# Kernel tuning notes

Measured on AMD Instinct MI355X. Metric: run time of the kernel, lower is better.

The kernel has to match this reference:

```python
"""Hybrid bidirectional encoder block with parallel head groups (Hymba-style).

Per layer l (DEPTH layers, weights stacked on a leading DEPTH axis):
  x = x + 1/2 * SwiGLU_1(RMSNorm(x))                        (macaron half-step FFN)
  u = RMSNorm(x) @ W_in        columns: [c_q | c_kv | k_rope | hyena v, x1, x2]
  a = MLA(c_q, c_kv, k_rope)   (B, S, 8*64)  bidirectional multi-head latent attention
  h = Hyena-2(v, x1, x2)       (B, S, 512)   bidirectional implicit long convolutions
  x = x + (per-head RMSNorm(concat(a, h)) * g) @ W_out      (16 head groups of 64)
  x = x + 1/2 * SwiGLU_2(RMSNorm(x))                        (macaron half-step FFN)
Output: RMSNorm(x).
Inputs: x (BATCH, SEQ, D_MODEL) float32 plus per-layer weights. Output (BATCH, SEQ, D_MODEL).
"""
import math
import jax, jax.numpy as jnp
from jax import lax

D_MODEL = 1024
BATCH = 8
SEQ = 4096
DEPTH = 1

MIX_WIDTH = D_MODEL
HEAD_GROUP_DIM = 64
MLA_HEADS = 8
MLA_NOPE_DIM = 64
MLA_ROPE_DIM = 32
MLA_V_DIM = HEAD_GROUP_DIM
MLA_Q_RANK = 256
MLA_KV_RANK = 128
ROPE_THETA = 10000.0
Q_BLOCK = 128
HYENA_CHANNELS = MIX_WIDTH - MLA_HEADS * MLA_V_DIM
HYENA_GROUPS = HYENA_CHANNELS // HEAD_GROUP_DIM
HYENA_ORDER = 2
SHORT_CONV = 3
FILTER_BANDS = 16
FILTER_EMB = 2 * FILTER_BANDS + 1
FILTER_HIDDEN = 64
DECAY_TARGET = 1e-2
FAST_DECAY_PCT = 0.3
SLOW_DECAY_PCT = 1.5
MAX_DECAY = math.log(DECAY_TARGET) / FAST_DECAY_PCT
MIN_DECAY = math.log(DECAY_TARGET) / SLOW_DECAY_PCT
N_GROUPS = MLA_HEADS + HYENA_GROUPS
IN_COLS = MLA_Q_RANK + MLA_KV_RANK + MLA_ROPE_DIM + (HYENA_ORDER + 1) * HYENA_CHANNELS
IN_SPLITS = (MLA_Q_RANK, MLA_Q_RANK + MLA_KV_RANK, MLA_Q_RANK + MLA_KV_RANK + MLA_ROPE_DIM)
FFN_HIDDEN = 2816
FFN_RES = 0.5
EPS = 1e-6


def rmsnorm(x, g):
    xf = x.astype(jnp.float32)
    y = xf * lax.rsqrt(jnp.mean(xf * xf, axis=-1, keepdims=True) + EPS)
    return y.astype(x.dtype) * g


def swiglu(x, w_gate, w_up, w_down):
    return (jax.nn.silu(x @ w_gate) * (x @ w_up)) @ w_down


def rope_tables(seq):
    inv = 1.0 / (ROPE_THETA ** (jnp.arange(0, MLA_ROPE_DIM, 2, dtype=jnp.float32) / MLA_ROPE_DIM))
    ang = jnp.arange(seq, dtype=jnp.float32)[:, None] * inv[None, :]
    return jnp.cos(ang), jnp.sin(ang)


def apply_rope(x, cos, sin):
    half = x.shape[-1] // 2
    x1, x2 = x[..., :half], x[..., half:]
    cos = cos.astype(x.dtype)
    sin = sin.astype(x.dtype)
    return jnp.concatenate([x1 * cos - x2 * sin, x1 * sin + x2 * cos], axis=-1)


def mla(c_q, c_kv, k_rope, q_norm_g, w_uq, kv_norm_g, w_ukv):
    """Bidirectional MLA. c_q (B,S,Q_RANK), c_kv (B,S,KV_RANK), k_rope (B,S,ROPE)."""
    B, S, _ = c_q.shape
    q = (rmsnorm(c_q, q_norm_g) @ w_uq).reshape(B, S, MLA_HEADS, MLA_NOPE_DIM + MLA_ROPE_DIM)
    kv = (rmsnorm(c_kv, kv_norm_g) @ w_ukv).reshape(B, S, MLA_HEADS, MLA_NOPE_DIM + MLA_V_DIM)
    q_nope, q_pe = q[..., :MLA_NOPE_DIM], q[..., MLA_NOPE_DIM:]
    k_nope, v = kv[..., :MLA_NOPE_DIM], kv[..., MLA_NOPE_DIM:]
    cos, sin = rope_tables(S)
    q_pe = apply_rope(q_pe, cos[:, None, :], sin[:, None, :])
    k_pe = apply_rope(k_rope, cos, sin)
    scale = (MLA_NOPE_DIM + MLA_ROPE_DIM) ** -0.5
    q = jnp.concatenate([q_nope, q_pe], axis=-1) * scale
    k = jnp.concatenate([k_nope, jnp.broadcast_to(k_pe[:, :, None, :], (B, S, MLA_HEADS, MLA_ROPE_DIM))], axis=-1)
    n_blk = S // Q_BLOCK
    q_blocks = q.reshape(B, n_blk, Q_BLOCK, MLA_HEADS, q.shape[-1]).transpose(1, 0, 2, 3, 4)

    def attend(qb):
        s = jnp.einsum('bqhd,bkhd->bhqk', qb, k).astype(jnp.float32)
        p = jax.nn.softmax(s, axis=-1).astype(v.dtype)
        return jnp.einsum('bhqk,bkhd->bqhd', p, v)

    out = lax.map(attend, q_blocks)
    return out.transpose(1, 0, 2, 3, 4).reshape(B, S, MLA_HEADS * MLA_V_DIM)


def short_conv(u, w, b):
    """Centred depthwise conv of width SHORT_CONV. u (B,S,C), w (SHORT_CONV,C)."""
    S = u.shape[1]
    pad = SHORT_CONV // 2
    up = jnp.pad(u, ((0, 0), (pad, SHORT_CONV - 1 - pad), (0, 0)))
    y = b
    for tap in range(SHORT_CONV):
        y = y + up[:, tap:tap + S] * w[tap]
    return y


def hyena_filters(L, w1, b1, w2, b2, w3, freq):
    """Implicit bidirectional filters; returns rfft of length-2L kernels, (L+1, ORDER, C)."""
    f32 = jnp.float32
    pos = jnp.arange(L, dtype=f32)
    t = pos / max(L - 1, 1)
    bands = jnp.linspace(1e-4, FILTER_BANDS - 1, FILTER_BANDS, dtype=f32)
    ang = (2.0 * math.pi * pos / L)[:, None] * bands[None, :]
    z = jnp.concatenate([t[:, None], jnp.cos(ang), -jnp.sin(ang)], axis=-1)
    fr = freq.astype(f32)
    h = jnp.sin(fr * (z @ w1.astype(f32) + b1.astype(f32)))
    h = jnp.sin(fr * (h @ w2.astype(f32) + b2.astype(f32)))
    h = h @ w3.astype(f32)
    deltas = jnp.abs(jnp.linspace(MIN_DECAY, MAX_DECAY, HYENA_CHANNELS, dtype=f32))
    decay = jnp.exp(-t[:, None] * deltas[None, :])
    h = h.reshape(L, HYENA_ORDER, 2, HYENA_CHANNELS) * decay[:, None, None, :]
    h_fwd, h_bwd = h[:, :, 0], h[:, :, 1]
    k = jnp.concatenate([h_fwd, jnp.zeros((1, HYENA_ORDER, HYENA_CHANNELS), f32), h_bwd[:0:-1]], axis=0)
    k = k / jnp.sum(jnp.abs(k), axis=0, keepdims=True)
    return jnp.fft.rfft(k, axis=0)


def fftconv(u, k_f, d):
    """Bidirectional linear convolution via zero-padded FFT plus skip. u (B,L,C)."""
    L = u.shape[1]
    uf32 = u.astype(jnp.float32)
    u_f = jnp.fft.rfft(uf32, n=2 * L, axis=1)
    y = jnp.fft.irfft(u_f * k_f[None], n=2 * L, axis=1)[:, :L]
    return (y + uf32 * d.astype(jnp.float32)).astype(u.dtype)


def hyena(u, conv_w, conv_b, w1, b1, w2, b2, w3, freq, d_skip):
    """Order-2 Hyena: z1 = v, z2 = x1 * (h1 * z1), y = x2 * (h2 * z2)."""
    L = u.shape[1]
    u = short_conv(u, conv_w, conv_b)
    v, x1, x2 = jnp.split(u, HYENA_ORDER + 1, axis=-1)
    k_f = hyena_filters(L, w1, b1, w2, b2, w3, freq)
    z = fftconv(v, k_f[:, 0], d_skip[0]) * x1
    z = fftconv(z, k_f[:, 1], d_skip[1]) * x2
    return z


def setup_inputs(seed: int = 0) -> dict:
    key = jax.random.key(seed)
    ks = iter(jax.random.split(key, 40))

    def nrm(shape, scale):
        return jax.random.normal(next(ks), shape, jnp.float32) * scale

    def gain(shape):
        return 1.0 + nrm(shape, 0.02)

    L_ = DEPTH
    return {
        'x': nrm((BATCH, SEQ, D_MODEL), 1.0),
        'ffn1_norm_g': gain((L_, D_MODEL)),
        'ffn1_w_gate': nrm((L_, D_MODEL, FFN_HIDDEN), D_MODEL ** -0.5),
        'ffn1_w_up': nrm((L_, D_MODEL, FFN_HIDDEN), D_MODEL ** -0.5),
        'ffn1_w_down': nrm((L_, FFN_HIDDEN, D_MODEL), FFN_HIDDEN ** -0.5),
        'mix_norm_g': gain((L_, D_MODEL)),
        'w_in': nrm((L_, D_MODEL, IN_COLS), D_MODEL ** -0.5),
        'q_norm_g': gain((L_, MLA_Q_RANK)),
        'w_uq': nrm((L_, MLA_Q_RANK, MLA_HEADS * (MLA_NOPE_DIM + MLA_ROPE_DIM)), MLA_Q_RANK ** -0.5),
        'kv_norm_g': gain((L_, MLA_KV_RANK)),
        'w_ukv': nrm((L_, MLA_KV_RANK, MLA_HEADS * (MLA_NOPE_DIM + MLA_V_DIM)), MLA_KV_RANK ** -0.5),
        'hyena_conv_w': nrm((L_, SHORT_CONV, (HYENA_ORDER + 1) * HYENA_CHANNELS), SHORT_CONV ** -0.5),
        'hyena_conv_b': nrm((L_, (HYENA_ORDER + 1) * HYENA_CHANNELS), 0.01),
        'filt_w1': nrm((L_, FILTER_EMB, FILTER_HIDDEN), FILTER_EMB ** -0.5),
        'filt_b1': nrm((L_, FILTER_HIDDEN), 0.01),
        'filt_w2': nrm((L_, FILTER_HIDDEN, FILTER_HIDDEN), FILTER_HIDDEN ** -0.5),
        'filt_b2': nrm((L_, FILTER_HIDDEN), 0.01),
        'filt_w3': nrm((L_, FILTER_HIDDEN, HYENA_ORDER * 2 * HYENA_CHANNELS), FILTER_HIDDEN ** -0.5),
        'filt_freq': gain((L_, FILTER_HIDDEN)),
        'hyena_d': nrm((L_, HYENA_ORDER, HYENA_CHANNELS), 0.1),
        'head_norm_g': gain((L_, MIX_WIDTH)),
        'w_out': nrm((L_, MIX_WIDTH, D_MODEL), MIX_WIDTH ** -0.5),
        'ffn2_norm_g': gain((L_, D_MODEL)),
        'ffn2_w_gate': nrm((L_, D_MODEL, FFN_HIDDEN), D_MODEL ** -0.5),
        'ffn2_w_up': nrm((L_, D_MODEL, FFN_HIDDEN), D_MODEL ** -0.5),
        'ffn2_w_down': nrm((L_, FFN_HIDDEN, D_MODEL), FFN_HIDDEN ** -0.5),
        'final_norm_g': gain((D_MODEL,)),
    }


def reference(x, ffn1_norm_g, ffn1_w_gate, ffn1_w_up, ffn1_w_down, mix_norm_g, w_in,
              q_norm_g, w_uq, kv_norm_g, w_ukv, hyena_conv_w, hyena_conv_b,
              filt_w1, filt_b1, filt_w2, filt_b2, filt_w3, filt_freq, hyena_d,
              head_norm_g, w_out, ffn2_norm_g, ffn2_w_gate, ffn2_w_up, ffn2_w_down,
              final_norm_g):
    B, S, _ = x.shape
    for l in range(DEPTH):
        x = x + FFN_RES * swiglu(rmsnorm(x, ffn1_norm_g[l]), ffn1_w_gate[l], ffn1_w_up[l], ffn1_w_down[l])
        u = rmsnorm(x, mix_norm_g[l]) @ w_in[l]
        c_q, c_kv, k_rope, u_hy = jnp.split(u, IN_SPLITS, axis=-1)
        a = mla(c_q, c_kv, k_rope, q_norm_g[l], w_uq[l], kv_norm_g[l], w_ukv[l])
        h = hyena(u_hy, hyena_conv_w[l], hyena_conv_b[l], filt_w1[l], filt_b1[l],
                  filt_w2[l], filt_b2[l], filt_w3[l], filt_freq[l], hyena_d[l])
        mix = jnp.concatenate([a, h], axis=-1).reshape(B, S, N_GROUPS, HEAD_GROUP_DIM)
        mix = rmsnorm(mix, head_norm_g[l].reshape(N_GROUPS, HEAD_GROUP_DIM)).reshape(B, S, MIX_WIDTH)
        x = x + mix @ w_out[l]
        x = x + FFN_RES * swiglu(rmsnorm(x, ffn2_norm_g[l]), ffn2_w_gate[l], ffn2_w_up[l], ffn2_w_down[l])
    return rmsnorm(x, final_norm_g)
```

## Files before the change

### kernel.hip

```cpp
#include <hip/hip_runtime.h>
#include <hip/hip_cooperative_groups.h>
#include <cstdio>
namespace cg = cooperative_groups;
namespace pg8 {
#define PG8_LAS __attribute__((address_space(3)))
typedef unsigned short bf16_t;
typedef short bf16x8 __attribute__((ext_vector_type(8)));
typedef float f32x4 __attribute__((ext_vector_type(4)));
typedef unsigned u32x4 __attribute__((ext_vector_type(4)));
constexpr int BM = 256, BK = 64, HALF = 128, HTB = HALF * BK * 2  , STAGE_BYTES = 8 * HTB, NXCD = 8, WGM = 8;

__host__ __device__ __forceinline__ int lds_byte(int r, int c) { const int st = (r >> 4) * 2 + (c >> 5), rr = r & 15, cc = c & 31, ob = rr * 64 + cc * 2; return st * 1024 + (ob ^ (((ob >> 9) & 1) << 5)); }
__host__ __device__ __forceinline__ void stage_rc(int b, int& R, int& C) { const int st = b / 1024, sb = b % 1024, swz = sb ^ (((sb >> 9) & 1) << 5); R = (st >> 1) * 16 + swz / 64; C = (st & 1) * 32 + (swz % 64) / 2; }
__host__ __device__ __forceinline__ int perm32(int rho) { const int n = rho >> 4, i = rho & 15; return 8 * (i >> 2) + 4 * n + (i & 3); }

struct Unit { int pm, pn; };
struct Gemm { const bf16_t* A; const bf16_t* Bt; int M, N, K; };

struct StaticOrder {
    int nM, nN, nwg, G, c;
    __host__ __device__ void init(int M, int N, int G_, int c_) { nM = M / BM; nN = N / BM; nwg = nM * nN; G = G_; c = c_; }
    __host__ __device__ bool next(int i, Unit& u) const {
        const long L = (long)i * G + c; if (L >= nwg) return false;
        int wgid = (int)L; { const int q = nwg / NXCD, r = nwg % NXCD, xcd = wgid % NXCD, off = wgid / NXCD; wgid = (xcd < r ? xcd * (q + 1) : r * (q + 1) + (xcd - r) * q) + off; }
        const int nig = WGM * nN, gid = wgid / nig, fm = gid * WGM, gsz = (nM - fm) < WGM ? (nM - fm) : WGM;
        u.pm = fm + ((wgid % nig) % gsz); u.pn = (wgid % nig) / gsz; return true;
    }
    __device__ __forceinline__ void a_ready(const Unit&) const {}
    __device__ __forceinline__ void done(const Unit&) const {}
};
typedef unsigned u32x2 __attribute__((ext_vector_type(2)));
typedef __bf16 bf16x2_t __attribute__((ext_vector_type(2)));
typedef float f32x2_t __attribute__((ext_vector_type(2)));
__device__ __forceinline__ unsigned pk2(float lo, float hi) { f32x2_t v = {lo, hi}; bf16x2_t b = __builtin_convertvector(v, bf16x2_t); return __builtin_bit_cast(unsigned, b); }
__device__ __forceinline__ float silu_mul(float g, float u) { return g * __builtin_amdgcn_rcpf(1.0f + __expf(-g)) * u; }
struct EpiSwiGLU {
    static constexpr bool PERM = true, AFTER_DRAIN = false;
    bf16_t* H; int ldh;
    __device__ __forceinline__ void operator()(const f32x4 (&acc)[2][2][4][2], const Unit& u, int wr, int wc, int fr, int fq) const {
        const int row0 = u.pm * BM + wr * 64 + fr, col0 = u.pn * HALF + wc * 32 + 8 * fq;
#pragma unroll
        for (int ai = 0; ai < 2; ++ai)
#pragma unroll
            for (int m = 0; m < 4; ++m) { bf16_t* rowp = H + (size_t)(row0 + ai * HALF + m * 16) * ldh + col0;
                const f32x4 g0 = acc[ai][0][m][0], g1 = acc[ai][0][m][1], u0 = acc[ai][1][m][0], u1 = acc[ai][1][m][1];
                u32x4 w; w.x = pk2(silu_mul(g0[0], u0[0]), silu_mul(g0[1], u0[1])); w.y = pk2(silu_mul(g0[2], u0[2]), silu_mul(g0[3], u0[3]));
                w.z = pk2(silu_mul(g1[0], u1[0]), silu_mul(g1[1], u1[1])); w.w = pk2(silu_mul(g1[2], u1[2]), silu_mul(g1[3], u1[3]));
                *(u32x4*)rowp = w; }
    }
};
struct EpiResid {
    static constexpr bool PERM = false, AFTER_DRAIN = false;
    const float* base; float* out; int ldc; float alpha;
    __device__ __forceinline__ void operator()(const f32x4 (&acc)[2][2][4][2], const Unit& u, int wr, int wc, int fr, int fq) const {
        const int row0 = u.pm * BM + wr * 64 + fr, col0 = u.pn * BM + wc * 32 + 4 * fq;
#pragma unroll
        for (int ai = 0; ai < 2; ++ai)
#pragma unroll
            for (int m = 0; m < 4; ++m) { const size_t off = (size_t)(row0 + ai * HALF + m * 16) * ldc + col0;
#pragma unroll
                for (int bj = 0; bj < 2; ++bj)
#pragma unroll
                    for (int n = 0; n < 2; ++n) { const size_t o = off + bj * HALF + n * 16; const f32x4 b = *(const f32x4*)(base + o); *(f32x4*)(out + o) = b + alpha * acc[ai][bj][m][n]; }
                asm volatile("" ::: "memory"); }
    }
};
struct EpiF32 {
    static constexpr bool PERM = false, AFTER_DRAIN = false;
    float* C; int ldc;
    __device__ __forceinline__ void operator()(const f32x4 (&acc)[2][2][4][2], const Unit& u, int wr, int wc, int fr, int fq) const {
        const int row0 = u.pm * BM + wr * 64 + fr, col0 = u.pn * BM + wc * 32 + 4 * fq;
#pragma unroll
        for (int ai = 0; ai < 2; ++ai)
#pragma unroll
            for (int m = 0; m < 4; ++m) { float* rowp = C + (size_t)(row0 + ai * HALF + m * 16) * ldc + col0;
#pragma unroll
                for (int bj = 0; bj < 2; ++bj)
#pragma unroll
                    for (int n = 0; n < 2; ++n) *(f32x4*)(rowp + bj * HALF + n * 16) = acc[ai][bj][m][n]; }
    }
};
struct EpiBf16P {
    static constexpr bool PERM = true, AFTER_DRAIN = false;
    bf16_t* O; size_t ldc;
    __device__ __forceinline__ void operator()(const f32x4 (&acc)[2][2][4][2], const Unit& u, int wr, int wc, int fr, int fq) const {
        const int row0 = u.pm * BM + wr * 64 + fr, col0 = u.pn * BM + wc * 32 + 8 * fq;
#pragma unroll
        for (int ai = 0; ai < 2; ++ai)
#pragma unroll
            for (int m = 0; m < 4; ++m) { bf16_t* rowp = O + (size_t)(row0 + ai * HALF + m * 16) * ldc + col0;
#pragma unroll
                for (int bj = 0; bj < 2; ++bj) { const f32x4 v0 = acc[ai][bj][m][0], v1 = acc[ai][bj][m][1];
                    u32x4 w; w.x = pk2(v0[0], v0[1]); w.y = pk2(v0[2], v0[3]); w.z = pk2(v1[0], v1[1]); w.w = pk2(v1[2], v1[3]);
                    *(u32x4*)(rowp + bj * HALF) = w; } }
    }
};
struct EpiQ {
    static constexpr bool PERM = false, AFTER_DRAIN = false;
    bf16_t* Q; const f32x2_t* tab; float scale;
    __device__ __forceinline__ void operator()(const f32x4 (&acc)[2][2][4][2], const Unit& u, int wr, int wc, int fr, int fq) const {
        const int row0 = u.pm * BM + wr * 64 + fr, colb = u.pn * BM + wc * 32;
#pragma unroll
        for (int ai = 0; ai < 2; ++ai)
#pragma unroll
            for (int m = 0; m < 4; ++m) { const int row = row0 + ai * HALF + m * 16, pos = row & 4095;
#pragma unroll
                for (int bj = 0; bj < 2; ++bj) { const int cgp = colb + bj * HALF; const bool pe = ((cgp >> 5) % 3) == 2;
                    f32x4 a = acc[ai][bj][m][0], b = acc[ai][bj][m][1];
                    if (pe) {
#pragma unroll
                        for (int e = 0; e < 4; ++e) { const f32x2_t cs = tab[pos * 16 + 4 * fq + e]; const float x1 = a[e], x2 = b[e]; a[e] = x1 * cs.x - x2 * cs.y; b[e] = x1 * cs.y + x2 * cs.x; } }
                    a = a * scale; b = b * scale;
                    bf16_t* qp = Q + (size_t)row * 768 + cgp + 4 * fq;
                    u32x2 w0; w0.x = pk2(a[0], a[1]); w0.y = pk2(a[2], a[3]); *(u32x2*)qp = w0;
                    u32x2 w1; w1.x = pk2(b[0], b[1]); w1.y = pk2(b[2], b[3]); *(u32x2*)(qp + 16) = w1;
                    asm volatile("" ::: "memory"); } }
    }
// ... 188 lines not shown
#pragma unroll
            for (int pp = 0; pp < 16; ++pp) acc[pp] += h2[pp * 64 + i] * w; }
        const int o = q >> 10, dir = (q >> 9) & 1, c = q & 511; const float delta = dmin + (float)c * ((dmax - dmin) / 511.0f);
        float sabs = 0.f;
#pragma unroll
        for (int pp = 0; pp < 16; ++pp) { const int t = pb * 16 + pp; const float v = acc[pp] * __expf(-((float)t / 4095.0f) * delta); acc[pp] = v; if (!(dir == 1 && t == 0)) sabs += fabsf(v); }
        float* dst = FILT + ((size_t)((o * 2 + dir) * 512 + c)) * 4096 + pb * 16;
#pragma unroll
        for (int k = 0; k < 4; ++k) *(f32x4*)(dst + 4 * k) = (f32x4){acc[4 * k], acc[4 * k + 1], acc[4 * k + 2], acc[4 * k + 3]};
        atomicAdd(&NORM[o * 512 + c], sabs); }
    __syncthreads();
}

constexpr int KL_STRIDE = 208, VL_STRIDE = 144, KL_BYTES = 64 * KL_STRIDE, VL_BYTES = 64 * VL_STRIDE, ATT_BUF = KL_BYTES + VL_BYTES;
__device__ __forceinline__ bf16x8 pack8(const f32x16& x, int s) {
    u32x4 p; p.x = pk2(x[8 * s], x[8 * s + 1]); p.y = pk2(x[8 * s + 2], x[8 * s + 3]); p.z = pk2(x[8 * s + 4], x[8 * s + 5]); p.w = pk2(x[8 * s + 6], x[8 * s + 7]);
    return __builtin_bit_cast(bf16x8, p);
}
__device__ __forceinline__ void attn_unit(const Params& p, LAS unsigned char* lds, int unit, int tid, int lane, int wave) {
    const int bh = unit >> 4, qb = unit & 15, b = bh >> 3, h = bh & 7, r = lane & 31, hh = lane >> 5;
    const float* Q = (const float*)(p.ws + WS_Q); const bf16_t* KN = (const bf16_t*)(p.ws + WS_KN); const bf16_t* KPE = (const bf16_t*)(p.ws + WS_KPE); const bf16_t* VT = (const bf16_t*)(p.ws + WS_VT);
    bf16_t* MIXN = (bf16_t*)(p.ws + WS_MIXN);
    const size_t tok0 = (size_t)b * SEQ, qrow = tok0 + qb * 256 + wave * 32 + r;
    bf16x8 qf[6];
    { const float QS = 0.14724352f;
      const float* qp = Q + qrow * 768 + 96 * h + 8 * hh;
#pragma unroll
      for (int ks = 0; ks < 4; ++ks) { const f32x4 a = *(const f32x4*)(qp + 16 * ks), b = *(const f32x4*)(qp + 16 * ks + 4);
          u32x4 w; w.x = pk2(a.x * QS, a.y * QS); w.y = pk2(a.z * QS, a.w * QS); w.z = pk2(b.x * QS, b.y * QS); w.w = pk2(b.z * QS, b.w * QS); qf[ks] = __builtin_bit_cast(bf16x8, w); }
      const f32x2_t* tab = (const f32x2_t*)(p.ws + WS_ROPE) + (size_t)((int)(qrow & 4095)) * 16 + 8 * hh;
      float x1[8], x2[8];
      { const f32x4 a = *(const f32x4*)(qp + 64), b = *(const f32x4*)(qp + 68), c = *(const f32x4*)(qp + 80), d = *(const f32x4*)(qp + 84);
        x1[0] = a.x; x1[1] = a.y; x1[2] = a.z; x1[3] = a.w; x1[4] = b.x; x1[5] = b.y; x1[6] = b.z; x1[7] = b.w;
        x2[0] = c.x; x2[1] = c.y; x2[2] = c.z; x2[3] = c.w; x2[4] = d.x; x2[5] = d.y; x2[6] = d.z; x2[7] = d.w; }
      float y1[8], y2[8];
#pragma unroll
      for (int j = 0; j < 8; ++j) { const f32x2_t cs = tab[j]; y1[j] = (x1[j] * cs.x - x2[j] * cs.y) * QS; y2[j] = (x1[j] * cs.y + x2[j] * cs.x) * QS; }
      u32x4 w; w.x = pk2(y1[0], y1[1]); w.y = pk2(y1[2], y1[3]); w.z = pk2(y1[4], y1[5]); w.w = pk2(y1[6], y1[7]); qf[4] = __builtin_bit_cast(bf16x8, w);
      w.x = pk2(y2[0], y2[1]); w.y = pk2(y2[2], y2[3]); w.z = pk2(y2[4], y2[5]); w.w = pk2(y2[6], y2[7]); qf[5] = __builtin_bit_cast(bf16x8, w); }
    const int kc1 = tid + 512; const bool has1 = tid < 256;
    const int key0 = tid / 12, part0 = tid - key0 * 12, key1 = kc1 / 12, part1 = kc1 - key1 * 12;
    const bf16_t* ks0 = part0 < 8 ? KN + (tok0 + key0) * 512 + 64 * h + 8 * part0 : KPE + (tok0 + key0) * 32 + 8 * (part0 - 8);
    const bf16_t* ks1 = part1 < 8 ? KN + (tok0 + key1) * 512 + 64 * h + 8 * part1 : KPE + (tok0 + key1) * 32 + 8 * (part1 - 8);
    const int kst0 = part0 < 8 ? 64 * 512 : 64 * 32, kst1 = part1 < 8 ? 64 * 512 : 64 * 32;
    const bf16_t* vs = VT + (size_t)(64 * h + (tid >> 3)) * MTOK + tok0 + 8 * (tid & 7);
    const int kd0 = key0 * KL_STRIDE + part0 * 16, kd1 = key1 * KL_STRIDE + part1 * 16, vd = KL_BYTES + (tid >> 3) * VL_STRIDE + (tid & 7) * 16;
    u32x4 rk0, rk1 = (u32x4){0u, 0u, 0u, 0u}, rv;
    rk0 = *(const u32x4*)ks0; if (has1) rk1 = *(const u32x4*)ks1; rv = *(const u32x4*)vs;
    *(LAS u32x4*)(lds + kd0) = rk0; if (has1) *(LAS u32x4*)(lds + kd1) = rk1; *(LAS u32x4*)(lds + vd) = rv;
    __syncthreads();
    f32x16 o0, o1;
#pragma unroll
    for (int i = 0; i < 16; ++i) { o0[i] = 0.f; o1[i] = 0.f; }
    float lsum = 0.f;
    for (int kt = 0; kt < 64; ++kt) {
        const int buf = kt & 1; const bool more = kt + 1 < 64;
        if (more) { rk0 = *(const u32x4*)(ks0 + (size_t)(kt + 1) * kst0); if (has1) rk1 = *(const u32x4*)(ks1 + (size_t)(kt + 1) * kst1); rv = *(const u32x4*)(vs + (kt + 1) * 64); }
        const LAS unsigned char* KLb = lds + buf * ATT_BUF; const LAS unsigned char* VLb = KLb + KL_BYTES;
        f32x16 s0, s1;
#pragma unroll
        for (int i = 0; i < 16; ++i) { s0[i] = 0.f; s1[i] = 0.f; }
#pragma unroll
        for (int ks = 0; ks < 6; ++ks) {
            const bf16x8 ka = *(const LAS bf16x8*)(KLb + r * KL_STRIDE + 32 * ks + 16 * hh);
            const bf16x8 kb = *(const LAS bf16x8*)(KLb + (32 + r) * KL_STRIDE + 32 * ks + 16 * hh);
            s0 = mfma32(ka, qf[ks], s0); s1 = mfma32(kb, qf[ks], s1); }
#pragma unroll
        for (int i = 0; i < 16; ++i) { s0[i] = __builtin_amdgcn_exp2f(s0[i]); s1[i] = __builtin_amdgcn_exp2f(s1[i]); lsum += s0[i] + s1[i]; }
        bf16x8 pf[2][2];
        pf[0][0] = pack8(s0, 0); pf[0][1] = pack8(s0, 1); pf[1][0] = pack8(s1, 0); pf[1][1] = pack8(s1, 1);
#pragma unroll
        for (int sub = 0; sub < 2; ++sub)
#pragma unroll
            for (int s = 0; s < 2; ++s) {
                const LAS unsigned char* vp = VLb + r * VL_STRIDE + (32 * sub + 16 * s + 4 * hh) * 2;
                const u32x2 lo0 = *(const LAS u32x2*)vp, hi0 = *(const LAS u32x2*)(vp + 16);
                const u32x2 lo1 = *(const LAS u32x2*)(vp + 32 * VL_STRIDE), hi1 = *(const LAS u32x2*)(vp + 32 * VL_STRIDE + 16);
                const bf16x8 va0 = __builtin_bit_cast(bf16x8, ((u32x4){lo0.x, lo0.y, hi0.x, hi0.y}));
                const bf16x8 va1 = __builtin_bit_cast(bf16x8, ((u32x4){lo1.x, lo1.y, hi1.x, hi1.y}));
                o0 = mfma32(va0, pf[sub][s], o0); o1 = mfma32(va1, pf[sub][s], o1); }
        if (more) { LAS unsigned char* nb = lds + (buf ^ 1) * ATT_BUF; *(LAS u32x4*)(nb + kd0) = rk0; if (has1) *(LAS u32x4*)(nb + kd1) = rk1; *(LAS u32x4*)(nb + vd) = rv; }
        __syncthreads();
    }
    const float l = lsum + __shfl_xor(lsum, 32); const float inv = 1.0f / l;
    float ss = 0.f;
#pragma unroll
    for (int i = 0; i < 16; ++i) { o0[i] *= inv; o1[i] *= inv; ss += o0[i] * o0[i] + o1[i] * o1[i]; }
    ss += __shfl_xor(ss, 32);
    const float rstd = 1.0f / sqrtf(ss * (1.0f / 64.0f) + EPSN);
    const float* hg = p.in[20] + 64 * h;
#pragma unroll
    for (int g = 0; g < 4; ++g) {
        const int dv0 = 8 * g + 4 * hh, dv1 = 32 + dv0;
        const f32x4 g0 = *(const f32x4*)(hg + dv0), g1 = *(const f32x4*)(hg + dv1);
        u32x2 w0, w1;
        w0.x = pk2(o0[4 * g] * rstd * g0.x, o0[4 * g + 1] * rstd * g0.y); w0.y = pk2(o0[4 * g + 2] * rstd * g0.z, o0[4 * g + 3] * rstd * g0.w);
        w1.x = pk2(o1[4 * g] * rstd * g1.x, o1[4 * g + 1] * rstd * g1.y); w1.y = pk2(o1[4 * g + 2] * rstd * g1.z, o1[4 * g + 3] * rstd * g1.w);
        *(u32x2*)(MIXN + qrow * 1024 + 64 * h + dv0) = w0; *(u32x2*)(MIXN + qrow * 1024 + 64 * h + dv1) = w1; }
}

constexpr int UT_STRIDE = 8192 + 16, UTL_BYTES = 8 * UT_STRIDE, RL_OFF = UTL_BYTES, RL1_OFF = 16384 + 64  , ZR_OFF = RL_OFF + 32768 + 128;
typedef short bf16x8_a4 __attribute__((ext_vector_type(8), aligned(4)));
__device__ __forceinline__ void hy_load_filter(const Params& p, LAS unsigned char* lds, int o, int c, int tid) {
    LAS bf16_t* RL = (LAS bf16_t*)(lds + RL_OFF);
    const float* FILT = (const float*)(p.ws + WS_FILT); const float* NORM = (const float*)(p.ws + WS_CTL);
    const float invn = 1.0f / NORM[o * 512 + c];
    const float* hf = FILT + (size_t)((o * 2 + 0) * 512 + c) * 4096; const float* hb = FILT + (size_t)((o * 2 + 1) * 512 + c) * 4096;
    float fv[16];
#pragma unroll
    for (int k = 0; k < 16; ++k) { const int i = tid + 512 * k; const int j = i - 4095; fv[k] = (k < 8) ? hf[4095 - i] : hb[j > 4095 ? 4095 : j]; }
#pragma unroll
    for (int k = 0; k < 16; ++k) { const int i = tid + 512 * k; const float v = (i < 8191) ? fv[k] * invn : 0.f;
        const bf16_t hv = (bf16_t)(pk2(v, 0.f) & 0xffffu); RL[i] = hv; if (i > 0) RL[RL1_OFF / 2 + i - 1] = hv; }
    if (tid == 0) RL[RL1_OFF / 2 + 8191] = 0;
}
#define HY_RD2(lo, hi, addr, o0, o1, o2, o3) asm volatile("ds_read2_b32 %0, %2 offset0:" #o0 " offset1:" #o1 "\n\tds_read2_b32 %1, %2 offset0:" #o2 " offset1:" #o3 : "=&v"(lo), "=&v"(hi) : "v"(addr))
#define HY_RDB(dst, addr, off) asm volatile("ds_read_b128 %0, %1 offset:" #off : "=&v"(dst) : "v"(addr))
__device__ __forceinline__ void hy_conv(LAS unsigned char* lds, f32x16 (&acc)[2][2], int lane, int wave) {
    const int r = lane & 31, hh = lane >> 5, bb = r & 7, t1o = r >> 3;
#pragma unroll
    for (int a = 0; a < 2; ++a)
#pragma unroll
        for (int b = 0; b < 2; ++b)
#pragma unroll
            for (int i = 0; i < 16; ++i) acc[a][b][i] = 0.f;
    const unsigned lbase = (unsigned)(size_t)lds;
    const int e00 = 4095 + 8 * hh - r;
    const unsigned a_cst = lbase + RL_OFF + ((e00 & 1) ? (RL1_OFF + 2 * (e00 - 1)) : 2 * e00) - 64;
    const unsigned b_cst = lbase + bb * UT_STRIDE + 16 * hh, z_addr = lbase + ZR_OFF;
    u32x2 wl[6], wh[6]; u32x4 Bq[2][4];
    { const unsigned a0 = a_cst - 128 * (8 * wave - 63);
      asm volatile("" ::: "memory");
      HY_RD2(wl[4], wh[4], a0, 32, 33, 34, 35); HY_RD2(wl[5], wh[5], a0, 40, 41, 42, 43); }
    for (int q = 0; q < 71; ++q) {
        const int d1 = 8 * wave - 63 + q;
        const unsigned aa = a_cst - 128 * d1;
        HY_RD2(wl[0], wh[0], aa, 0, 1, 2, 3); HY_RD2(wl[1], wh[1], aa, 8, 9, 10, 11); HY_RD2(wl[2], wh[2], aa, 16, 17, 18, 19); HY_RD2(wl[3], wh[3], aa, 24, 25, 26, 27);
// ... 115 lines not shown
__device__ __forceinline__ void xcd_barrier_complete(unsigned* bar, unsigned x, unsigned& nloc, unsigned& nx) {
    const unsigned G = gridDim.x * gridDim.y * gridDim.z;
    unsigned sum, cnt, mine, sp = 0u;
    for (;;) {
        sum = 0u; cnt = 0u; mine = 0u;
#pragma unroll
        for (unsigned j = 0; j < 16; ++j) { const unsigned c = xb_ld(&bar[XB_XCNT(j)]); sum += c; cnt += (c > 0u) ? 1u : 0u; mine = (j == x) ? c : mine; }
        if (sum == G) break;
        __builtin_amdgcn_s_sleep(1);
        if ((++sp & 255u) == 0u) { if (xb_ld(&bar[XB_TMO])) break; if (sp > XB_SPIN_CAP) { atomicAdd(&bar[XB_TMO], 1u); break; } }
    }
    nloc = mine > 0u ? mine : 1u; nx = cnt > 0u ? cnt : 1u;
}

__device__ __forceinline__ void xcd_barrier(const XcdBarrier& b) {
    asm volatile("s_waitcnt vmcnt(0)" ::: "memory");
    __syncthreads();
    if (threadIdx.x == 0) {
        unsigned* bar = b.bar;
        __builtin_amdgcn_s_waitcnt(0);
        unsigned nloc = b.st[0], nx = b.st[1];
        if (nloc == 0u) { xcd_barrier_complete(bar, b.x, nloc, nx); b.st[0] = nloc; b.st[1] = nx; }
        const unsigned old = xb_add(&bar[XB_XSUB(b.x)], 1u);
        const unsigned gen = old / nloc;
        if (old + 1u == (gen + 1u) * nloc) {
            __builtin_amdgcn_fence(__ATOMIC_RELEASE, "agent");
            asm volatile("s_waitcnt vmcnt(0)" ::: "memory");
            const unsigned og = xb_add(&bar[XB_TOP], 1u);
            const unsigned tg = og / nx;
            if (og + 1u == (tg + 1u) * nx) xb_add(&bar[XB_TOPGEN], 1u);
            else XB_SPIN(xb_ld(&bar[XB_TOPGEN]) == tg, bar);
            __builtin_amdgcn_fence(__ATOMIC_ACQUIRE, "agent");
            xb_add(&bar[XB_XGEN(b.x)], 1u);
            asm volatile("s_waitcnt vmcnt(0)" ::: "memory");
        } else {
            XB_SPIN(xb_ld(&bar[XB_XGEN(b.x)]) == gen, bar);
            __builtin_amdgcn_fence(__ATOMIC_ACQUIRE, "agent");
            asm volatile("s_waitcnt vmcnt(0)" ::: "memory");
        }
    }
    __syncthreads();
}

__global__ void __launch_bounds__(512) fwd_megakernel(Params p) {
    extern __shared__ __attribute__((aligned(16))) unsigned char lds_raw[];
    LAS unsigned char* lds = (LAS unsigned char*)lds_raw;
    cg::grid_group grid = cg::this_grid();
    const int tid = threadIdx.x, lane = tid & 63, wave = __builtin_amdgcn_readfirstlane(tid >> 6);
    const int G = gridDim.x, bx = blockIdx.x;
    const int vcu = (G % 8 == 0) ? (bx % 8) * (G / 8) + bx / 8 : bx;
    const int gw = vcu * 8 + wave, NGW = G * 8;
    unsigned char* ws = p.ws;
    const int lo = p.ph_lo, hi = p.ph_hi;
    volatile LAS unsigned* bst = (volatile LAS unsigned*)(lds + LDS_BYTES - 64);
    if (tid < 2) bst[tid] = 0u;
    __syncthreads();
    const XcdBarrier xbar = xcd_barrier_post((unsigned*)(ws + WS_BAR), bst);
#ifndef P0SEL
#define P0SEL 15
#endif
#ifndef REPMASK
#define REPMASK 0
#endif
#define NREP(k) ((((REPMASK) >> (k)) & 1) ? 2 : 1)
#ifndef P6SEL
#define P6SEL 7
#endif
#ifndef PHMASK
#define PHMASK 0xffff
#endif
#define IN(k) (((PHMASK >> (k)) & 1) && lo <= (k) && (k) < hi)
#define SEAM(k) do { if (IN(k) && IN((k) + 1)) { if ((k) == 0) grid.sync(); else xcd_barrier(xbar); if ((REPMASK >> 15) & 1) xcd_barrier(xbar); } } while (0)
    bf16_t* XN = (bf16_t*)(ws + WS_XN); bf16_t* HB = (bf16_t*)(ws + WS_H);

    if (IN(0)) {
        LAS float* scr = (LAS float*)(lds + wave * 16384);
        constexpr int I_GU = 16 * 176, I_D = 44 * 32, I_INA = 16 * 16, I_INB = 16 * 48, I_UQ = 4 * 24, I_UK = 4 * 16, I_OUT = 16 * 32;
        constexpr int NITEMS = 2 * (I_GU + I_D) + I_INA + I_INB + I_UQ + 2 * I_UK + I_OUT;
        for (int rep = 0; rep < NREP(0); ++rep) if (P0SEL & 1) for (int it = gw; it < NITEMS; it += NGW) {
            int r = it;
            bool done = false;
#pragma unroll
            for (int f = 0; f < 2; ++f) {
                if (done) break;
                const float* wg = p.in[f ? 23 : 2]; const float* wu = p.in[f ? 24 : 3]; const float* wd = p.in[f ? 25 : 4];
                bf16_t* GU = (bf16_t*)(ws + (f ? WS_W2GU : WS_W1GU)); bf16_t* DD = (bf16_t*)(ws + (f ? WS_W2D : WS_W1D));
                if (r < I_GU) { const int kb = r / 176, nb = r - kb * 176, pn = nb >> 3, rb = nb & 7;
                    tr_item(rb < 4 ? wg : wu, FFH, 128 * pn + 32 * (rb & 3), 64 * kb, true, GU, DM, 32 * nb, scr, lane); done = true; break; }
                r -= I_GU;
                if (r < I_D) { const int kb = r / 32, nb = r - kb * 32; tr_item(wd, DM, 32 * nb, 64 * kb, true, DD, FFH, 32 * nb, scr, lane); done = true; break; }
                r -= I_D;
            }
            if (done) continue;
            if (r < I_INA) { const int kb = r / 16, nb = r - kb * 16; tr_item(p.in[6], 1952, 32 * nb, 64 * kb, nb < 13, (bf16_t*)(ws + WS_WINA), DM, 32 * nb, scr, lane); continue; } r -= I_INA;
            if (r < I_INB) { const int kb = r / 48, nb = r - kb * 48; tr_item(p.in[6], 1952, 416 + 32 * nb, 64 * kb, true, (bf16_t*)(ws + WS_WINB), DM, 32 * nb, scr, lane); continue; } r -= I_INB;
            if (r < I_UQ) { const int kb = r / 24, nb = r - kb * 24; tr_item(p.in[8], 768, 32 * nb, 64 * kb, true, (bf16_t*)(ws + WS_WUQ), 256, 32 * nb, scr, lane); continue; } r -= I_UQ;
            if (r < I_UK) { const int kb = r / 16, nb = r - kb * 16; tr_item(p.in[10], 1024, 128 * (nb >> 1) + 32 * (nb & 1), 64 * kb, kb < 2, (bf16_t*)(ws + WS_WUK), 256, 32 * nb, scr, lane); continue; } r -= I_UK;
            if (r < I_UK) { const int kb = r / 16, nb = r - kb * 16; tr_item(p.in[10], 1024, 128 * (nb >> 1) + 64 + 32 * (nb & 1), 64 * kb, kb < 2, (bf16_t*)(ws + WS_WUV), 256, 32 * nb, scr, lane); continue; } r -= I_UK;
            { const int kb = r / 32, nb = r - kb * 32; tr_item(p.in[21], DM, 32 * nb, 64 * kb, true, (bf16_t*)(ws + WS_WOUT), DM, 32 * nb, scr, lane); }
        }
        if (P0SEL & 2) { f32x2_t* tab = (f32x2_t*)(ws + WS_ROPE);
          for (int idx = gw * 64 + lane; idx < SEQ * 16; idx += NGW * 64) { const int s = idx >> 4, i = idx & 15;
              const float inv = exp2f(-(float)i * 0.8304820237218406f); const float ang = (float)s * inv; float sn, cs; sincos_rr(ang, sn, cs); tab[idx] = (f32x2_t){cs, sn}; } }
        __syncthreads();
        if (P0SEL & 4) for (int pb = bx; pb < 256; pb += G) filter_block(p, lds, pb, tid);
        for (int rep = 0; rep < NREP(13); ++rep) if (P0SEL & 8) for (int m = gw; m < MTOK; m += NGW) rms_row_bf16(p.in[0] + (size_t)m * DM, p.in[1], XN + (size_t)m * DM, lane);
    }
    SEAM(0);
    if (IN(1)) for (int rep = 0; rep < NREP(1); ++rep) { __syncthreads(); pg8::Gemm g{XN, (const bf16_t*)(ws + WS_W1GU), MTOK, 2 * FFH, DM}; pg8::StaticOrder S; S.init(MTOK, 2 * FFH, G, bx);
        pg8::EpiSwiGLU E{HB, FFH}; pg8::gemm_phase<pg8::EpiSwiGLU, pg8::StaticOrder>(lds, g, S, E); }
    SEAM(1);
    if (IN(2)) for (int rep = 0; rep < NREP(2); ++rep) { __syncthreads(); pg8::Gemm g{HB, (const bf16_t*)(ws + WS_W1D), MTOK, DM, FFH}; pg8::StaticOrder S; S.init(MTOK, DM, G, bx);
        pg8::EpiResid E{p.in[0], p.out, DM, 0.5f}; pg8::gemm_phase<pg8::EpiResid, pg8::StaticOrder>(lds, g, S, E); }
    SEAM(2);
    if (IN(3)) for (int rep = 0; rep < NREP(3); ++rep) { for (int m = gw; m < MTOK; m += NGW) rms_row_bf16(p.out + (size_t)m * DM, p.in[5], XN + (size_t)m * DM, lane); }
    SEAM(3);
    if (IN(4)) for (int rep = 0; rep < NREP(4); ++rep) { __syncthreads();
        { pg8::Gemm g{XN, (const bf16_t*)(ws + WS_WINA), MTOK, 512, DM}; pg8::StaticOrder S; S.init(MTOK, 512, G, bx);
          pg8::EpiF32 E{(float*)(ws + WS_UA), 512}; pg8::gemm_phase<pg8::EpiF32, pg8::StaticOrder>(lds, g, S, E); }
        { pg8::Gemm g{(const bf16_t*)(ws + WS_WINB), XN, 1536, MTOK, DM}; pg8::StaticOrder S; S.init(1536, MTOK, G, bx);
          pg8::EpiBf16P E{(bf16_t*)(ws + WS_UT), (size_t)MTOK}; pg8::gemm_phase<pg8::EpiBf16P, pg8::StaticOrder>(lds, g, S, E); } }
    SEAM(4);
    if (IN(5)) for (int rep = 0; rep < NREP(5); ++rep) {
        const float* UA = (const float*)(ws + WS_UA); bf16_t* CQN = (bf16_t*)(ws + WS_CQN); bf16_t* CKVN = (bf16_t*)(ws + WS_CKVN); bf16_t* KPE = (bf16_t*)(ws + WS_KPE);
        const f32x2_t* tab = (const f32x2_t*)(ws + WS_ROPE);
        const f32x4 gq = ((const f32x4*)p.in[7])[lane]; const f32x4 gk = lane < 32 ? ((const f32x4*)p.in[9])[lane] : (f32x4){0.f, 0.f, 0.f, 0.f};
        for (int row = gw; row < MTOK; row += NGW) {
            const f32x4* ur = (const f32x4*)(UA + (size_t)row * 512);
            const f32x4 a = ur[lane], bq = ur[64 + lane];
            const float rq = 1.0f / sqrtf(wave_sum((a.x * a.x + a.y * a.y) + (a.z * a.z + a.w * a.w)) * (1.0f / 256.0f) + EPSN);
            u32x2 w; w.x = pk2(a.x * rq * gq.x, a.y * rq * gq.y); w.y = pk2(a.z * rq * gq.z, a.w * rq * gq.w);
            *((u32x2*)(CQN + (size_t)row * 256) + lane) = w;
            const float skv = lane < 32 ? (bq.x * bq.x + bq.y * bq.y) + (bq.z * bq.z + bq.w * bq.w) : 0.f;
            const float rkv = 1.0f / sqrtf(wave_sum(skv) * (1.0f / 128.0f) + EPSN);
            u32x2 wk = (u32x2){0u, 0u};
            if (lane < 32) { wk.x = pk2(bq.x * rkv * gk.x, bq.y * rkv * gk.y); wk.y = pk2(bq.z * rkv * gk.z, bq.w * rkv * gk.w); }
            *((u32x2*)(CKVN + (size_t)row * 256) + lane) = wk;
            f32x4 pr; pr.x = __shfl_xor(bq.x, 4); pr.y = __shfl_xor(bq.y, 4); pr.z = __shfl_xor(bq.z, 4); pr.w = __shfl_xor(bq.w, 4);
            if (lane >= 32 && lane < 40) { const int pos = row & 4095; const bool first = lane < 36; const int i0 = 4 * ((lane - 32) & 3);
                float ov[4];
#pragma unroll
                for (int e = 0; e < 4; ++e) { const f32x2_t cs = tab[pos * 16 + i0 + e]; const float x1 = first ? bq[e] : pr[e], x2 = first ? pr[e] : bq[e]; ov[e] = first ? x1 * cs.x - x2 * cs.y : x1 * cs.y + x2 * cs.x; }
                u32x2 wo; wo.x = pk2(ov[0], ov[1]); wo.y = pk2(ov[2], ov[3]);
                *(u32x2*)(KPE + (size_t)row * 32 + 4 * (lane - 32)) = wo; }
        }
    }
    SEAM(5);
    if (IN(6)) for (int rep = 0; rep < NREP(6); ++rep) { __syncthreads();
        if (P6SEL & 1) { pg8::Gemm g{(const bf16_t*)(ws + WS_CQN), (const bf16_t*)(ws + WS_WUQ), MTOK, 768, 256}; pg8::StaticOrder S; S.init(MTOK, 768, G, bx);
          pg8::EpiF32 E{(float*)(ws + WS_Q), 768}; pg8::gemm_phase<pg8::EpiF32, pg8::StaticOrder>(lds, g, S, E); }
        if (P6SEL & 2) { pg8::Gemm g{(const bf16_t*)(ws + WS_CKVN), (const bf16_t*)(ws + WS_WUK), MTOK, 512, 256}; pg8::StaticOrder S; S.init(MTOK, 512, G, bx);
          pg8::EpiBf16P E{(bf16_t*)(ws + WS_KN), (size_t)512}; pg8::gemm_phase<pg8::EpiBf16P, pg8::StaticOrder>(lds, g, S, E); }
        if (P6SEL & 4) { pg8::Gemm g{(const bf16_t*)(ws + WS_WUV), (const bf16_t*)(ws + WS_CKVN), 512, MTOK, 256}; pg8::StaticOrder S; S.init(512, MTOK, G, bx);
          pg8::EpiBf16P E{(bf16_t*)(ws + WS_VT), (size_t)MTOK}; pg8::gemm_phase<pg8::EpiBf16P, pg8::StaticOrder>(lds, g, S, E); } }
    SEAM(6);
    if (IN(7)) { __syncthreads();
        for (int rep = 0; rep < NREP(7); ++rep) for (int u = vcu; u < 1024; u += G) attn_unit(p, lds, u, tid, lane, wave);
        __syncthreads();
        for (int rep = 0; rep < NREP(14); ++rep) for (int c = bx; c < 512; c += G) hyena_channel(p, lds, c, tid, lane, wave);
    }
    SEAM(7);
    if (IN(8)) for (int rep = 0; rep < NREP(8); ++rep) {
        const bf16_t* HYT = (const bf16_t*)(ws + WS_HYT); bf16_t* MIXN = (bf16_t*)(ws + WS_MIXN); const float* hg = p.in[20] + 512;
        for (int it = gw; it < 8 * (MTOK / 64); it += NGW) { const int grp = it & 7, row = (it >> 3) * 64 + lane;
            float v[64]; float ss = 0.f;
#pragma unroll
            for (int cc = 0; cc < 64; ++cc) { v[cc] = bf2f(HYT[(size_t)(64 * grp + cc) * MTOK + row]); ss += v[cc] * v[cc]; }
            const float rstd = 1.0f / sqrtf(ss * (1.0f / 64.0f) + EPSN);
            bf16_t* dst = MIXN + (size_t)row * 1024 + 512 + 64 * grp;
#pragma unroll
            for (int k = 0; k < 8; ++k) { const float* gp = hg + 64 * grp + 8 * k;
                u32x4 w; w.x = pk2(v[8 * k] * rstd * gp[0], v[8 * k + 1] * rstd * gp[1]); w.y = pk2(v[8 * k + 2] * rstd * gp[2], v[8 * k + 3] * rstd * gp[3]);
                w.z = pk2(v[8 * k + 4] * rstd * gp[4], v[8 * k + 5] * rstd * gp[5]); w.w = pk2(v[8 * k + 6] * rstd * gp[6], v[8 * k + 7] * rstd * gp[7]);
                *(u32x4*)(dst + 8 * k) = w; } }
    }
    SEAM(8);
    if (IN(9)) { __syncthreads(); pg8::Gemm g{(const bf16_t*)(ws + WS_MIXN), (const bf16_t*)(ws + WS_WOUT), MTOK, DM, DM}; pg8::StaticOrder S; S.init(MTOK, DM, G, bx);
        pg8::EpiResid E{p.out, p.out, DM, 1.0f}; pg8::gemm_phase<pg8::EpiResid, pg8::StaticOrder>(lds, g, S, E); }
    SEAM(9);
    if (IN(10)) for (int rep = 0; rep < NREP(10); ++rep) { for (int m = gw; m < MTOK; m += NGW) rms_row_bf16(p.out + (size_t)m * DM, p.in[22], XN + (size_t)m * DM, lane); }
    SEAM(10);
    if (IN(11)) for (int rep = 0; rep < NREP(11); ++rep) { __syncthreads(); pg8::Gemm g{XN, (const bf16_t*)(ws + WS_W2GU), MTOK, 2 * FFH, DM}; pg8::StaticOrder S; S.init(MTOK, 2 * FFH, G, bx);
        pg8::EpiSwiGLU E{HB, FFH}; pg8::gemm_phase<pg8::EpiSwiGLU, pg8::StaticOrder>(lds, g, S, E); }
    SEAM(11);
    if (IN(12)) { __syncthreads(); pg8::Gemm g{HB, (const bf16_t*)(ws + WS_W2D), MTOK, DM, FFH}; pg8::StaticOrder S; S.init(MTOK, DM, G, bx);
        pg8::EpiResid E{p.out, p.out, DM, 0.5f}; pg8::gemm_phase<pg8::EpiResid, pg8::StaticOrder>(lds, g, S, E); }
    SEAM(12);
    if (IN(13)) {
        const f32x4* gr = (const f32x4*)p.in[26] + lane;
        for (int m = gw; m < MTOK; m += NGW) { f32x4* xr = (f32x4*)(p.out + (size_t)m * DM) + lane; f32x4 v[4]; float s = 0.f;
#pragma unroll
            for (int j = 0; j < 4; ++j) { v[j] = xr[64 * j]; s += (v[j].x * v[j].x + v[j].y * v[j].y) + (v[j].z * v[j].z + v[j].w * v[j].w); }
            const float rstd = 1.0f / sqrtf(wave_sum(s) * (1.0f / DM) + EPSN);
#pragma unroll
            for (int j = 0; j < 4; ++j) xr[64 * j] = v[j] * rstd * gr[64 * j]; }
    }
#undef IN
#undef SEAM
}

// ... 28 lines not shown
```

Baseline: 2.321 ms.

## Fuse MLA latent RMSNorm and k-rope into W_in GEMM epilogue, drop phase 5

Adds a GEMM epilogue that computes per-row RMSNorm of c_q and c_kv, using an LDS cross-wave reduction, and applies RoPE to k_rope, writing the bf16 CQN/CKVN/KPE outputs directly. This removes the f32 UA round trip through global memory, the separate normalization phase 5, and one grid-wide sync seam. It is enabled only when G==256 and phases 4 and 5 run in the same launch, and it adds extra __syncthreads in the epilogue. The attention loop also drops the zero-init of the score accumulators by starting the first MFMA from a zero constant, and accumulates the softmax row sum with packed 2-wide adds.

```diff
diff --git a/kernel.hip b/kernel.hip
--- a/kernel.hip
+++ b/kernel.hip
@@ -63,6 +63,48 @@
 #pragma unroll
                     for (int n = 0; n < 2; ++n) { const size_t o = off + bj * HALF + n * 16; const f32x4 b = *(const f32x4*)(base + o); *(f32x4*)(out + o) = b + alpha * acc[ai][bj][m][n]; }
                 asm volatile("" ::: "memory"); }
+    }
+};
+struct EpiUA {
+    static constexpr bool PERM = false, AFTER_DRAIN = true;
+    bf16_t* CQN; bf16_t* CKVN; bf16_t* KPE; const float* qg; const float* kvg; const f32x2_t* tab;
+    __device__ __forceinline__ void fused(f32x4 (&acc)[2][2][4][2], const Unit& u, int wr, int wc, int fr, int fq, PG8_LAS unsigned char* lds, int wid, int lane) const {
+        PG8_LAS float* P = (PG8_LAS float*)lds;
+        const bool isq = (u.pn == 0);
+#pragma unroll
+        for (int ai = 0; ai < 2; ++ai)
+#pragma unroll
+            for (int m = 0; m < 4; ++m) { float sq = 0.f;
+#pragma unroll
+                for (int bj = 0; bj < 2; ++bj) if (isq || bj == 0)
+#pragma unroll
+                    for (int n = 0; n < 2; ++n) { const f32x4 v = acc[ai][bj][m][n]; sq += (v[0] * v[0] + v[1] * v[1]) + (v[2] * v[2] + v[3] * v[3]); }
+                sq += __shfl_xor(sq, 16); sq += __shfl_xor(sq, 32);
+                if (fq == 0) P[(ai * HALF + wr * 64 + m * 16 + fr) * 4 + wc] = sq; }
+        __syncthreads();
+        const float invn = isq ? (1.0f / 256.0f) : (1.0f / 128.0f);
+        const int row0 = u.pm * BM + wr * 64 + fr;
+#pragma unroll
+        for (int ai = 0; ai < 2; ++ai)
+#pragma unroll
+            for (int m = 0; m < 4; ++m) { const int lr = ai * HALF + wr * 64 + m * 16 + fr, row = u.pm * BM + lr;
+                const f32x4 pp = *(const PG8_LAS f32x4*)(P + lr * 4);
+                const float rstd = 1.0f / sqrtf(((pp[0] + pp[1]) + (pp[2] + pp[3])) * invn + 1e-6f);
+#pragma unroll
+                for (int bj = 0; bj < 2; ++bj)
+#pragma unroll
+                    for (int n = 0; n < 2; ++n) { const int col = bj * HALF + wc * 32 + n * 16 + 4 * fq; const f32x4 v = acc[ai][bj][m][n];
+                        u32x2 w = (u32x2){0u, 0u};
+                        if (isq) { const f32x4 g = *(const f32x4*)(qg + col); w.x = pk2(v[0] * rstd * g[0], v[1] * rstd * g[1]); w.y = pk2(v[2] * rstd * g[2], v[3] * rstd * g[3]); *(u32x2*)(CQN + (size_t)row * 256 + col) = w; }
+                        else { if (bj == 0) { const f32x4 g = *(const f32x4*)(kvg + col); w.x = pk2(v[0] * rstd * g[0], v[1] * rstd * g[1]); w.y = pk2(v[2] * rstd * g[2], v[3] * rstd * g[3]); }
+                               *(u32x2*)(CKVN + (size_t)row * 256 + col) = w; } }
+                if (!isq && wc == 0) { const int pos = row & 4095; const f32x4 x1 = acc[ai][1][m][0], x2 = acc[ai][1][m][1]; float y1[4], y2[4];
+#pragma unroll
+                    for (int e = 0; e < 4; ++e) { const f32x2_t cs = tab[pos * 16 + 4 * fq + e]; y1[e] = x1[e] * cs.x - x2[e] * cs.y; y2[e] = x1[e] * cs.y + x2[e] * cs.x; }
+                    u32x2 a; a.x = pk2(y1[0], y1[1]); a.y = pk2(y1[2], y1[3]); u32x2 b; b.x = pk2(y2[0], y2[1]); b.y = pk2(y2[2], y2[3]);
+                    *(u32x2*)(KPE + (size_t)row * 32 + 4 * fq) = a; *(u32x2*)(KPE + (size_t)row * 32 + 16 + 4 * fq) = b; }
+                asm volatile("" ::: "memory"); }
+        __syncthreads();
     }
 };
 struct EpiF32 {
@@ -357,21 +399,25 @@
     f32x16 o0, o1;
 #pragma unroll
     for (int i = 0; i < 16; ++i) { o0[i] = 0.f; o1[i] = 0.f; }
-    float lsum = 0.f;
+    f32x2_t lsum2 = {0.f, 0.f};
     for (int kt = 0; kt < 64; ++kt) {
         const int buf = kt & 1; const bool more = kt + 1 < 64;
         if (more) { rk0 = *(const u32x4*)(ks0 + (size_t)(kt + 1) * kst0); if (has1) rk1 = *(const u32x4*)(ks1 + (size_t)(kt + 1) * kst1); rv = *(const u32x4*)(vs + (kt + 1) * 64); }
         const LAS unsigned char* KLb = lds + buf * ATT_BUF; const LAS unsigned char* VLb = KLb + KL_BYTES;
         f32x16 s0, s1;
-#pragma unroll
-        for (int i = 0; i < 16; ++i) { s0[i] = 0.f; s1[i] = 0.f; }
-#pragma unroll
-        for (int ks = 0; ks < 6; ++ks) {
+        { const f32x16 zero16 = {0.f, 0.f, 0.f, 0.f, 0.f, 0.f, 0.f, 0.f, 0.f, 0.f, 0.f, 0.f, 0.f, 0.f, 0.f, 0.f};
+          const bf16x8 ka = *(const LAS bf16x8*)(KLb + r * KL_STRIDE + 16 * hh);
+          const bf16x8 kb = *(const LAS bf16x8*)(KLb + (32 + r) * KL_STRIDE + 16 * hh);
+          s0 = mfma32(ka, qf[0], zero16); s1 = mfma32(kb, qf[0], zero16); }
+#pragma unroll
+        for (int ks = 1; ks < 6; ++ks) {
             const bf16x8 ka = *(const LAS bf16x8*)(KLb + r * KL_STRIDE + 32 * ks + 16 * hh);
             const bf16x8 kb = *(const LAS bf16x8*)(KLb + (32 + r) * KL_STRIDE + 32 * ks + 16 * hh);
             s0 = mfma32(ka, qf[ks], s0); s1 = mfma32(kb, qf[ks], s1); }
 #pragma unroll
-        for (int i = 0; i < 16; ++i) { s0[i] = __builtin_amdgcn_exp2f(s0[i]); s1[i] = __builtin_amdgcn_exp2f(s1[i]); lsum += s0[i] + s1[i]; }
+        for (int i = 0; i < 16; ++i) { s0[i] = __builtin_amdgcn_exp2f(s0[i]); s1[i] = __builtin_amdgcn_exp2f(s1[i]); }
+#pragma unroll
+        for (int i = 0; i < 16; i += 2) { lsum2 += (f32x2_t){s0[i], s0[i + 1]}; lsum2 += (f32x2_t){s1[i], s1[i + 1]}; }
         bf16x8 pf[2][2];
         pf[0][0] = pack8(s0, 0); pf[0][1] = pack8(s0, 1); pf[1][0] = pack8(s1, 0); pf[1][1] = pack8(s1, 1);
 #pragma unroll
@@ -387,7 +433,7 @@
         if (more) { LAS unsigned char* nb = lds + (buf ^ 1) * ATT_BUF; *(LAS u32x4*)(nb + kd0) = rk0; if (has1) *(LAS u32x4*)(nb + kd1) = rk1; *(LAS u32x4*)(nb + vd) = rv; }
         __syncthreads();
     }
-    const float l = lsum + __shfl_xor(lsum, 32); const float inv = 1.0f / l;
+    const float lsum = lsum2.x + lsum2.y; const float l = lsum + __shfl_xor(lsum, 32); const float inv = 1.0f / l;
     float ss = 0.f;
 #pragma unroll
     for (int i = 0; i < 16; ++i) { o0[i] *= inv; o1[i] *= inv; ss += o0[i] * o0[i] + o1[i] * o1[i]; }
@@ -609,6 +655,7 @@
     const int gw = vcu * 8 + wave, NGW = G * 8;
     unsigned char* ws = p.ws;
     const int lo = p.ph_lo, hi = p.ph_hi;
+    const bool fuse5 = (G == 256) && (lo <= 4 && 5 < hi);
     volatile LAS unsigned* bst = (volatile LAS unsigned*)(lds + LDS_BYTES - 64);
     if (tid < 2) bst[tid] = 0u;
     __syncthreads();
@@ -673,12 +720,15 @@
     if (IN(3)) for (int rep = 0; rep < NREP(3); ++rep) { for (int m = gw; m < MTOK; m += NGW) rms_row_bf16(p.out + (size_t)m * DM, p.in[5], XN + (size_t)m * DM, lane); }
     SEAM(3);
     if (IN(4)) for (int rep = 0; rep < NREP(4); ++rep) { __syncthreads();
-        { pg8::Gemm g{XN, (const bf16_t*)(ws + WS_WINA), MTOK, 512, DM}; pg8::StaticOrder S; S.init(MTOK, 512, G, bx);
+        if (fuse5) { pg8::Gemm g{XN, (const bf16_t*)(ws + WS_WINA), MTOK, 512, DM}; pg8::StaticOrder S; S.init(MTOK, 512, G, bx);
+          pg8::EpiUA E{(bf16_t*)(ws + WS_CQN), (bf16_t*)(ws + WS_CKVN), (bf16_t*)(ws + WS_KPE), p.in[7], p.in[9], (const f32x2_t*)(ws + WS_ROPE)};
+          pg8::gemm_phase<pg8::EpiUA, pg8::StaticOrder>(lds, g, S, E); }
+        else { pg8::Gemm g{XN, (const bf16_t*)(ws + WS_WINA), MTOK, 512, DM}; pg8::StaticOrder S; S.init(MTOK, 512, G, bx);
           pg8::EpiF32 E{(float*)(ws + WS_UA), 512}; pg8::gemm_phase<pg8::EpiF32, pg8::StaticOrder>(lds, g, S, E); }
         { pg8::Gemm g{(const bf16_t*)(ws + WS_WINB), XN, 1536, MTOK, DM}; pg8::StaticOrder S; S.init(1536, MTOK, G, bx);
           pg8::EpiBf16P E{(bf16_t*)(ws + WS_UT), (size_t)MTOK}; pg8::gemm_phase<pg8::EpiBf16P, pg8::StaticOrder>(lds, g, S, E); } }
     SEAM(4);
-    if (IN(5)) for (int rep = 0; rep < NREP(5); ++rep) {
+    if (IN(5) && !fuse5) for (int rep = 0; rep < NREP(5); ++rep) {
         const float* UA = (const float*)(ws + WS_UA); bf16_t* CQN = (bf16_t*)(ws + WS_CQN); bf16_t* CKVN = (bf16_t*)(ws + WS_CKVN); bf16_t* KPE = (bf16_t*)(ws + WS_KPE);
         const f32x2_t* tab = (const f32x2_t*)(ws + WS_ROPE);
         const f32x4 gq = ((const f32x4*)p.in[7])[lane]; const f32x4 gk = lane < 32 ? ((const f32x4*)p.in[9])[lane] : (f32x4){0.f, 0.f, 0.f, 0.f};
@@ -702,7 +752,7 @@
                 *(u32x2*)(KPE + (size_t)row * 32 + 4 * (lane - 32)) = wo; }
         }
     }
-    SEAM(5);
+    if (!fuse5) SEAM(5);
     if (IN(6)) for (int rep = 0; rep < NREP(6); ++rep) { __syncthreads();
         if (P6SEL & 1) { pg8::Gemm g{(const bf16_t*)(ws + WS_CQN), (const bf16_t*)(ws + WS_WUQ), MTOK, 768, 256}; pg8::StaticOrder S; S.init(MTOK, 768, G, bx);
           pg8::EpiF32 E{(float*)(ws + WS_Q), 768}; pg8::gemm_phase<pg8::EpiF32, pg8::StaticOrder>(lds, g, S, E); }
```

After: 2.295 ms. About the same (-1.2%).
